# Kernel optimization log

Hardware: AMD Instinct MI355X
Metric: run time of the kernel (lower is better)

## Reference

```python
"""Hybrid autoregressive decoder trunk with parallel head groups.

Each of DEPTH layers: h = RMSNorm(x); one combined input projection of h whose
columns are partitioned among three head groups (multi-head latent attention with
decoupled rotary key, differential attention with ALiBi, RWKV-7 time mixing) plus
a SiLU gate path of the full mixing width. Each group output is multiplied by its
slice of SiLU(gate); the groups are concatenated, mapped by one output projection
and added to the residual stream. A final RMSNorm closes the trunk.

Inputs:  x (BATCH, SEQ, D_MODEL) float32, positions (SEQ,) int32, per-layer
         weights stacked on a leading DEPTH axis (RWKV value-residual weights on a
         leading DEPTH-1 axis, used by layers 1..DEPTH-1).
Output:  (BATCH, SEQ, D_MODEL).
"""
import math
import jax, jax.numpy as jnp
from jax import lax
import numpy as np

D_MODEL = 1024
BATCH = 16
SEQ = 2048
DEPTH = 2

F32 = jnp.float32
D_MIX = D_MODEL
NORM_EPS = 1e-6
Q_BLOCK = 128
MLA_HEADS = 6
MLA_NOPE = 64
MLA_ROPE = 32
MLA_V = 64
MLA_Q_RANK = 256
MLA_KV_RANK = 128
ROPE_THETA = 10000.0
MLA_W = MLA_HEADS * MLA_V
DIFF_HEADS = 4
DIFF_DH = 32
DIFF_W = DIFF_HEADS * 2 * DIFF_DH
DIFF_SUBLN_EPS = 1e-5
RW_HEADS = 6
RW_N = 64
RW_W = RW_HEADS * RW_N
RW_DECAY_RANK = 64
RW_AAA_RANK = 64
RW_MV_RANK = 32
RW_GN_EPS = 64e-5
RW_SHIFT_BASE = 3 * RW_W + RW_DECAY_RANK + RW_AAA_RANK
C_BASE = MLA_Q_RANK + MLA_KV_RANK + MLA_ROPE + 3 * DIFF_W + D_MIX + RW_SHIFT_BASE


def _split(t, sizes):
    return jnp.split(t, np.cumsum(sizes).tolist(), axis=-1)


def _rmsnorm(x, g, eps=NORM_EPS):
    xf = x.astype(F32)
    y = xf * lax.rsqrt(jnp.mean(xf * xf, axis=-1, keepdims=True) + eps) * g.astype(F32)
    return y.astype(x.dtype)


def _rope(t, positions):
    half = t.shape[-1] // 2
    inv = ROPE_THETA ** (-jnp.arange(half, dtype=F32) / half)
    ang = positions.astype(F32)[:, None] * inv[None, :]
    cos = jnp.cos(ang)[None, :, None, :]
    sin = jnp.sin(ang)[None, :, None, :]
    t = t.astype(F32)
    t1, t2 = t[..., :half], t[..., half:]
    return jnp.concatenate([t1 * cos - t2 * sin, t1 * sin + t2 * cos], axis=-1)


def _causal_mask(q0, kend):
    q_idx = q0 + jnp.arange(Q_BLOCK)
    k_idx = jnp.arange(kend)
    return k_idx[None, :] <= q_idx[:, None]


def _alibi_slopes(n):
    return 2.0 ** (-8.0 * jnp.arange(1, n + 1, dtype=F32) / n)


def _mla_branch(cq, ckv, kpe, positions, g_q, g_kv, w_uq, w_ukv):
    B, S, _ = cq.shape
    dt = cq.dtype
    q = (_rmsnorm(cq, g_q) @ w_uq).reshape(B, S, MLA_HEADS, MLA_NOPE + MLA_ROPE)
    kv = (_rmsnorm(ckv, g_kv) @ w_ukv).reshape(B, S, MLA_HEADS, MLA_NOPE + MLA_V)
    q_nope, q_pe = q[..., :MLA_NOPE], q[..., MLA_NOPE:]
    k_nope, v = kv[..., :MLA_NOPE], kv[..., MLA_NOPE:]
    q_pe = _rope(q_pe, positions)
    k_pe = jnp.broadcast_to(_rope(kpe[:, :, None, :], positions), (B, S, MLA_HEADS, MLA_ROPE))
    q = jnp.concatenate([q_nope.astype(F32), q_pe], axis=-1).transpose(0, 2, 1, 3)
    k = jnp.concatenate([k_nope.astype(F32), k_pe], axis=-1).transpose(0, 2, 1, 3)
    v = v.astype(F32).transpose(0, 2, 1, 3)
    scale = (MLA_NOPE + MLA_ROPE) ** -0.5
    outs = []
    for q0 in range(0, S, Q_BLOCK):
        kend = q0 + Q_BLOCK
        s = jnp.einsum('bhqd,bhkd->bhqk', q[:, :, q0:kend], k[:, :, :kend]) * scale
        s = jnp.where(_causal_mask(q0, kend), s, -jnp.inf)
        p = jax.nn.softmax(s, axis=-1)
        outs.append(jnp.einsum('bhqk,bhkd->bhqd', p, v[:, :, :kend]))
    o = jnp.concatenate(outs, axis=2)
    return o.transpose(0, 2, 1, 3).reshape(B, S, MLA_W).astype(dt)


def _diff_branch(q, k, v, positions, lam, g_sub, layer):
    B, S, _ = q.shape
    dt = q.dtype
    q = q.astype(F32).reshape(B, S, DIFF_HEADS, 2, DIFF_DH).transpose(0, 2, 3, 1, 4)
    k = k.astype(F32).reshape(B, S, DIFF_HEADS, 2, DIFF_DH).transpose(0, 2, 3, 1, 4)
    v = v.astype(F32).reshape(B, S, DIFF_HEADS, 2 * DIFF_DH).transpose(0, 2, 1, 3)
    lam = lam.astype(F32)
    lam_init = 0.8 - 0.6 * math.exp(-0.3 * (layer + 1))
    lam_full = jnp.exp(jnp.sum(lam[0] * lam[1])) - jnp.exp(jnp.sum(lam[2] * lam[3])) + lam_init
    slopes = _alibi_slopes(DIFF_HEADS)[None, :, None, None, None]
    pos = positions.astype(F32)
    scale = DIFF_DH ** -0.5
    outs = []
    for q0 in range(0, S, Q_BLOCK):
        kend = q0 + Q_BLOCK
        s = jnp.einsum('bhmqd,bhmkd->bhmqk', q[:, :, :, q0:kend], k[:, :, :, :kend]) * scale
        dist = jnp.abs(pos[q0:kend, None] - pos[None, :kend])
        s = s - slopes * dist
        s = jnp.where(_causal_mask(q0, kend), s, -jnp.inf)
        p = jax.nn.softmax(s, axis=-1)
        a = p[:, :, 0] - lam_full * p[:, :, 1]
        outs.append(jnp.einsum('bhqk,bhkd->bhqd', a, v[:, :, :kend]))
    o = jnp.concatenate(outs, axis=2)
    o = _rmsnorm(o, g_sub, DIFF_SUBLN_EPS) * (1.0 - lam_init)
    return o.transpose(0, 2, 1, 3).reshape(B, S, DIFF_W).astype(dt)


def _wkv7_scan(r, w, k, v, a, b):
    B, S, H, N = r.shape

    def step(state, inp):
        r_t, w_t, k_t, v_t, a_t, b_t = inp
        sa = jnp.einsum('bhvk,bhk->bhv', state, a_t)
        state = (state * w_t[:, :, None, :] + sa[..., None] * b_t[:, :, None, :]
                 + v_t[..., None] * k_t[:, :, None, :])
        return state, jnp.einsum('bhvk,bhk->bhv', state, r_t)

    xs = tuple(jnp.moveaxis(t, 1, 0) for t in (r, w, k, v, a, b))
    _, ys = lax.scan(step, jnp.zeros((B, H, N, N), F32), xs)
    return jnp.moveaxis(ys, 0, 1)


def _rwkv7_branch(p, mu, w0, w2, a0, a2, k_k, k_a, r_k, ln_w, ln_b, v_first, v0, v2):
    B, S, _ = p.shape
    dt = p.dtype
    p = p.astype(F32)
    prev = jnp.pad(p, ((0, 0), (1, 0), (0, 0)))[:, :S]
    xs = p + (prev - p) * mu.astype(F32)
    r, k, v, hw, ha, hv = _split(xs, [RW_W, RW_W, RW_W, RW_DECAY_RANK, RW_AAA_RANK])
    w = -jax.nn.softplus(-(w0 + jnp.tanh(hw) @ w2)) - 0.5
    a = jax.nn.sigmoid(a0 + ha @ a2)
    if v_first is None:
        v_first = v
    else:
        v = v + (v_first - v) * jax.nn.sigmoid(v0 + hv @ v2)
    heads = lambda t: t.reshape(B, S, RW_HEADS, RW_N)
    kk = heads(k * k_k)
    kk = kk / jnp.maximum(jnp.sqrt(jnp.sum(kk * kk, axis=-1, keepdims=True)), 1e-12)
    k = k * (1.0 + (a - 1.0) * k_a)
    r, k, v, a = heads(r), heads(k), heads(v), heads(a)
    decay = jnp.exp(-jnp.exp(heads(w)))
    y = _wkv7_scan(r, decay, k, v, -kk, kk * a)
    mean = jnp.mean(y, axis=-1, keepdims=True)
    var = jnp.mean(jnp.square(y - mean), axis=-1, keepdims=True)
    y = ((y - mean) * lax.rsqrt(var + RW_GN_EPS) * ln_w.reshape(RW_HEADS, RW_N)
         + ln_b.reshape(RW_HEADS, RW_N))
    y = y + jnp.sum(r * k * r_k, axis=-1, keepdims=True) * v
    return y.reshape(B, S, RW_W).astype(dt), v_first


def setup_inputs(seed: int = 0) -> dict:
    key = jax.random.key(seed)
    ks = iter(jax.random.split(key, 32))
    normal = lambda shape, scale: jax.random.normal(next(ks), shape, F32) * scale
    gain = lambda shape: 1.0 + normal(shape, 0.02)
    uniform = lambda shape, lo, hi: jax.random.uniform(next(ks), shape, F32, lo, hi)
    L, Lv = DEPTH, DEPTH - 1
    x = normal((BATCH, SEQ, D_MODEL), 1.0)
    offset = jax.random.randint(next(ks), (), 0, 4096, dtype=jnp.int32)
    positions = offset + jnp.arange(SEQ, dtype=jnp.int32)
    return {
        'x': x,
        'positions': positions,
        'pre_g': gain((L, D_MODEL)),
        'w_in': normal((L, D_MODEL, C_BASE), D_MODEL ** -0.5),
        'w_in_vres': normal((Lv, D_MODEL, RW_MV_RANK), D_MODEL ** -0.5),
        'w_out': normal((L, D_MIX, D_MODEL), D_MIX ** -0.5),
        'mla_gq': gain((L, MLA_Q_RANK)),
        'mla_gkv': gain((L, MLA_KV_RANK)),
        'mla_wuq': normal((L, MLA_Q_RANK, MLA_HEADS * (MLA_NOPE + MLA_ROPE)), MLA_Q_RANK ** -0.5),
        'mla_wukv': normal((L, MLA_KV_RANK, MLA_HEADS * (MLA_NOPE + MLA_V)), MLA_KV_RANK ** -0.5),
        'diff_lam': normal((L, 4, DIFF_DH), 0.1),
        'diff_gsub': gain((L, 2 * DIFF_DH)),
        'rw_mu': uniform((L, RW_SHIFT_BASE), 0.0, 1.0),
        'rw_mu_vres': uniform((Lv, RW_MV_RANK), 0.0, 1.0),
        'rw_w0': uniform((L, RW_W), -6.0, -1.0),
        'rw_w2': normal((L, RW_DECAY_RANK, RW_W), RW_DECAY_RANK ** -0.5),
        'rw_a0': normal((L, RW_W), 0.1),
        'rw_a2': normal((L, RW_AAA_RANK, RW_W), RW_AAA_RANK ** -0.5),
        'rw_v0': 1.0 + normal((Lv, RW_W), 0.1),
        'rw_v2': normal((Lv, RW_MV_RANK, RW_W), RW_MV_RANK ** -0.5),
        'rw_kk': 0.85 + normal((L, RW_W), 0.02),
        'rw_ka': gain((L, RW_W)),
        'rw_rk': normal((L, RW_HEADS, RW_N), 0.1),
        'rw_lnw': gain((L, RW_W)),
        'rw_lnb': normal((L, RW_W), 0.02),
        'final_g': gain((D_MODEL,)),
    }


def reference(x, positions, pre_g, w_in, w_in_vres, w_out, mla_gq, mla_gkv, mla_wuq, mla_wukv,
              diff_lam, diff_gsub, rw_mu, rw_mu_vres, rw_w0, rw_w2, rw_a0, rw_a2, rw_v0, rw_v2,
              rw_kk, rw_ka, rw_rk, rw_lnw, rw_lnb, final_g):
    v_first = None
    for layer in range(DEPTH):
        h = _rmsnorm(x, pre_g[layer])
        if layer == 0:
            w_comb, mu = w_in[0], rw_mu[0]
            v0, v2 = None, None
        else:
            w_comb = jnp.concatenate([w_in[layer], w_in_vres[layer - 1]], axis=1)
            mu = jnp.concatenate([rw_mu[layer], rw_mu_vres[layer - 1]], axis=0)
            v0, v2 = rw_v0[layer - 1], rw_v2[layer - 1]
        proj = h @ w_comb
        cq, ckv, kpe, dq, dk, dv, gate, rw = _split(
            proj, [MLA_Q_RANK, MLA_KV_RANK, MLA_ROPE, DIFF_W, DIFF_W, DIFF_W, D_MIX])
        o_mla = _mla_branch(cq, ckv, kpe, positions, mla_gq[layer], mla_gkv[layer],
                            mla_wuq[layer], mla_wukv[layer])
        o_diff = _diff_branch(dq, dk, dv, positions, diff_lam[layer], diff_gsub[layer], layer)
        o_rw, v_first = _rwkv7_branch(rw, mu, rw_w0[layer], rw_w2[layer], rw_a0[layer], rw_a2[layer],
                                      rw_kk[layer], rw_ka[layer], rw_rk[layer], rw_lnw[layer],
                                      rw_lnb[layer], v_first, v0, v2)
        g_mla, g_diff, g_rw = _split(gate, [MLA_W, DIFF_W])
        mixed = jnp.concatenate([o_mla * jax.nn.silu(g_mla), o_diff * jax.nn.silu(g_diff),
                                 o_rw * jax.nn.silu(g_rw)], axis=-1)
        x = x + mixed @ w_out[layer]
    return _rmsnorm(x, final_g)
```

## Files before the change

### kernel.hip

```cpp
#include <hip/hip_runtime.h>
#include <hip/hip_cooperative_groups.h>
#include <cstdio>
#include <cstdint>
namespace cg = cooperative_groups;

#ifndef PROBE
#define PROBE 0
#endif
#ifndef MK_LAUNCHES
#define MK_LAUNCHES 1
#endif

typedef unsigned short bf16_t;
typedef short bf16x8 __attribute__((ext_vector_type(8)));
typedef float f32x4 __attribute__((ext_vector_type(4)));
#define DI __device__ __forceinline__

constexpr int NB = 16, SEQ = 2048, T = NB * SEQ, DM = 1024;
constexpr int NP = 3584;
constexpr int LDPA = 1536;
constexpr int LDPB = 1728;
constexpr int NPHASE = 9;
constexpr int NTH = 256;
constexpr int NSCAN = 192, NMLA = 96 * 16, NDIFF = 64 * 32, NATT = NMLA + NDIFF;

constexpr size_t OFF_CTL = 0;
constexpr size_t OFF_TAB = 4096;
constexpr size_t SZ_WC = (size_t)NP * 1024 * 2;
constexpr size_t OFF_WC = OFF_TAB + 262144;
constexpr size_t SZ_WO = (size_t)1024 * 1024 * 2;
constexpr size_t OFF_WO = OFF_WC + 2 * SZ_WC;
constexpr size_t SZ_WUQ = (size_t)640 * 256 * 2;
constexpr size_t OFF_WUQ = OFF_WO + 2 * SZ_WO;
constexpr size_t SZ_WUKV = (size_t)768 * 128 * 2;
constexpr size_t OFF_WUKV = OFF_WUQ + 2 * SZ_WUQ;
constexpr size_t SZ_L = (size_t)384 * 64 * 2;
constexpr size_t OFF_W2 = OFF_WUKV + 2 * SZ_WUKV;
constexpr size_t OFF_A2 = OFF_W2 + 2 * SZ_L;
constexpr size_t OFF_V2 = OFF_A2 + 2 * SZ_L;
constexpr size_t OFF_R1 = OFF_V2 + SZ_L;
constexpr size_t SZ_QK = (size_t)T * 576 * 2;
constexpr size_t OFF_PA = OFF_R1 + 2 * SZ_QK;
constexpr size_t OFF_R2 = OFF_PA + (size_t)T * LDPA * 2;
constexpr size_t OFF_VTM = OFF_R2 + (size_t)T * LDPB * 2;
constexpr size_t OFF_VTD = OFF_VTM + (size_t)T * 384 * 2;
constexpr size_t SZ_SC = (size_t)T * 384 * 2;
constexpr size_t OFF_SC = OFF_VTD + (size_t)T * 256 * 2;
constexpr size_t OFF_LA = OFF_SC + 6 * SZ_SC;
constexpr size_t OFF_CU = OFF_LA + (size_t)T * 192 * 2;
constexpr size_t WS_END = OFF_CU + 2 * 4096 * 4;
static_assert(OFF_R1 % 256 == 0, "align");

struct KP { const float* in[26]; float* out; unsigned char* ws; int ph_lo, ph_hi; };

DI unsigned f2bf(float f) { unsigned u = __float_as_uint(f); return (u + 0x7fffu + ((u >> 16) & 1u)) >> 16; }
DI float bf2f(bf16_t h) { return __uint_as_float(((unsigned)h) << 16); }
DI unsigned pk2(float a, float b) { return f2bf(a) | (f2bf(b) << 16); }
DI void store4bf(bf16_t* p, f32x4 v) { uint2 u; u.x = pk2(v[0], v[1]); u.y = pk2(v[2], v[3]); *(uint2*)p = u; }
DI f32x4 up4(uint2 u) { f32x4 r; r[0] = __uint_as_float(u.x << 16); r[1] = __uint_as_float(u.x & 0xffff0000u); r[2] = __uint_as_float(u.y << 16); r[3] = __uint_as_float(u.y & 0xffff0000u); return r; }
DI f32x4 load4bf(const bf16_t* p) { return up4(*(const uint2*)p); }
DI float wave_sum(float v) {
#pragma unroll
  for (int o = 1; o < 64; o <<= 1) v += __shfl_xor(v, o);
  return v;
}
DI float ex2(float x) { return __builtin_amdgcn_exp2f(x); }
DI float fexp(float x) { return __builtin_amdgcn_exp2f(x * 1.4426950408889634f); }
DI float sigm(float x) { return 1.f / (1.f + fexp(-x)); }
DI float silu(float x) { return x / (1.f + fexp(-x)); }
template <int CTRL> DI float dppmov(float x) { return __builtin_bit_cast(float, __builtin_amdgcn_update_dpp(0, __builtin_bit_cast(int, x), CTRL, 0xF, 0xF, true)); }
DI float rowsum16(float x) {
  x += dppmov<0xB1>(x);
  x += dppmov<0x4E>(x);
  x += dppmov<0x124>(x);
  x += dppmov<0x128>(x);
  return x;
}
DI int otid() { int t = threadIdx.x; asm volatile("" : "+v"(t)); return t; }
#define MFMA16(a, b, c) __builtin_amdgcn_mfma_f32_16x16x32_bf16((a), (b), (c), 0, 0, 0)

template <int MI, class Epi>
DI void gemm_tile(unsigned char* lds, const bf16_t* __restrict__ A, int lda, const bf16_t* __restrict__ Bt, int ldb, int K, int row0, int col0, const Epi& epi) {
  constexpr int BM = 32 * MI;
  bf16_t* sA = (bf16_t*)lds;
  bf16_t* sB = sA + BM * 72;
  const int tid = otid(), lane = tid & 63, w = tid >> 6, wm = w >> 1, wn = w & 1, lr = lane & 15, g = lane >> 4;
  const int sr = tid >> 3, skc = tid & 7;
  const bf16_t* gA = A + (size_t)(row0 + sr) * lda + skc * 8;
  const bf16_t* gB = Bt + (size_t)(col0 + sr) * ldb + skc * 8;
  uint4 ra0, ra1, ra2 = {0u, 0u, 0u, 0u}, ra3 = {0u, 0u, 0u, 0u}, rb0, rb1, rb2, rb3;
#define G_LOAD(k0_) do { ra0 = *(const uint4*)(gA + (k0_)); ra1 = *(const uint4*)(gA + (size_t)32 * lda + (k0_)); \
    if (MI == 4) { ra2 = *(const uint4*)(gA + (size_t)64 * lda + (k0_)); ra3 = *(const uint4*)(gA + (size_t)96 * lda + (k0_)); } \
    rb0 = *(const uint4*)(gB + (k0_)); rb1 = *(const uint4*)(gB + (size_t)32 * ldb + (k0_)); rb2 = *(const uint4*)(gB + (size_t)64 * ldb + (k0_)); rb3 = *(const uint4*)(gB + (size_t)96 * ldb + (k0_)); } while (0)
  G_LOAD(0);
  f32x4 acc[MI][4];
#pragma unroll
  for (int mi = 0; mi < MI; ++mi)
#pragma unroll
    for (int ni = 0; ni < 4; ++ni) acc[mi][ni] = (f32x4){0.f, 0.f, 0.f, 0.f};
  const int nk = K >> 6;
  for (int kt = 0; kt < nk; ++kt) {
    __syncthreads();
    *(uint4*)(sA + sr * 72 + skc * 8) = ra0; *(uint4*)(sA + (sr + 32) * 72 + skc * 8) = ra1;
    if (MI == 4) { *(uint4*)(sA + (sr + 64) * 72 + skc * 8) = ra2; *(uint4*)(sA + (sr + 96) * 72 + skc * 8) = ra3; }
    *(uint4*)(sB + sr * 72 + skc * 8) = rb0; *(uint4*)(sB + (sr + 32) * 72 + skc * 8) = rb1; *(uint4*)(sB + (sr + 64) * 72 + skc * 8) = rb2; *(uint4*)(sB + (sr + 96) * 72 + skc * 8) = rb3;
    __syncthreads();
    if (kt + 1 < nk) G_LOAD((kt + 1) * 64);
#pragma unroll
    for (int ks = 0; ks < 2; ++ks) {
      bf16x8 af[MI], bfr[4];
#pragma unroll
      for (int mi = 0; mi < MI; ++mi) af[mi] = *(const bf16x8*)(sA + (wm * 16 * MI + mi * 16 + lr) * 72 + ks * 32 + g * 8);
#pragma unroll
      for (int ni = 0; ni < 4; ++ni) bfr[ni] = *(const bf16x8*)(sB + (wn * 64 + ni * 16 + lr) * 72 + ks * 32 + g * 8);
#pragma unroll
      for (int mi = 0; mi < MI; ++mi)
#pragma unroll
        for (int ni = 0; ni < 4; ++ni) acc[mi][ni] = MFMA16(bfr[ni], af[mi], acc[mi][ni]);
    }
  }
#pragma unroll
  for (int mi = 0; mi < MI; ++mi)
#pragma unroll
    for (int ni = 0; ni < 4; ++ni) epi(row0 + wm * 16 * MI + mi * 16 + lr, col0 + wn * 64 + ni * 16 + 4 * g, acc[mi][ni]);
#undef G_LOAD
}

struct EpiRoute {
  bf16_t* pA; bf16_t* pB; bf16_t* VtD; int ncols;
  DI void operator()(int row, int col, f32x4 v) const {
    if (col >= ncols) return;
    if (col < 416) store4bf(pB + (size_t)row * LDPB + col, v);
    else if (col < 928) store4bf(pA + (size_t)row * LDPA + (col - 416), v);
    else if (col < 1184) {
      const int c = col - 928, h = c >> 6, dv = c & 63, b = row >> 11, s = row & 2047;
      bf16_t* q = VtD + ((size_t)((b * 4 + h) * 64 + dv)) * 2048 + s;
      q[0] = (bf16_t)f2bf(v[0]); q[2048] = (bf16_t)f2bf(v[1]); q[4096] = (bf16_t)f2bf(v[2]); q[6144] = (bf16_t)f2bf(v[3]);
    }
    else if (col < 2208) store4bf(pA + (size_t)row * LDPA + 512 + (col - 1184), v);
    else store4bf(pB + (size_t)row * LDPB + 416 + (col - 2208), v);
  }
};
struct EpiQ {
  bf16_t* Qm; const float* rs; int row0;
  DI void operator()(int row, int col, f32x4 v) const {
    if (col >= 576) return;
    const float r = rs[row - row0]; v = v * r;
    store4bf(Qm + (size_t)row * 576 + col, v);
  }
};
struct EpiKV {
  bf16_t* Km; bf16_t* VtM; const float* rs; int row0;
  DI void operator()(int row, int col, f32x4 v) const {
    const float r = rs[row - row0]; v = v * r;
    const int head = col >> 7, c = col & 127;
    if (c < 64) store4bf(Km + (size_t)row * 576 + head * 96 + c, v);
    else {
      const int b = row >> 11, s = row & 2047;
      bf16_t* q = VtM + ((size_t)((b * 6 + head) * 64 + (c - 64))) * 2048 + s;
      q[0] = (bf16_t)f2bf(v[0]); q[2048] = (bf16_t)f2bf(v[1]); q[4096] = (bf16_t)f2bf(v[2]); q[6144] = (bf16_t)f2bf(v[3]);
    }
  }
};
struct EpiW {
  bf16_t* wbuf; const float* w0;
  DI void operator()(int row, int col, f32x4 v) const {
    f32x4 o;
#pragma unroll
    for (int i = 0; i < 4; ++i) { const float val = v[i] + w0[col + i]; const float wv = -__logf(1.f + fexp(-val)) - 0.5f; o[i] = -fexp(wv); }
    store4bf(wbuf + (size_t)row * 384 + col, o);
  }
};
struct EpiA {
  bf16_t* abuf; bf16_t* kbuf; const float* a0; const float* ka;
  DI void operator()(int row, int col, f32x4 v) const {
    f32x4 kr = load4bf(kbuf + (size_t)row * 384 + col), a, kn;
#pragma unroll
    for (int i = 0; i < 4; ++i) { a[i] = sigm(v[i] + a0[col + i]); kn[i] = kr[i] * (1.f + (a[i] - 1.f) * ka[col + i]); }
    store4bf(abuf + (size_t)row * 384 + col, a);
    store4bf(kbuf + (size_t)row * 384 + col, kn);
  }
};
struct EpiV {
  bf16_t* vbuf; const bf16_t* pB; const float* v0; const float* mu;
  DI void operator()(int row, int col, f32x4 v) const {
    const int s = row & 2047;
    f32x4 p = load4bf(pB + (size_t)row * LDPB + 416 + 768 + col), pr = (f32x4){0.f, 0.f, 0.f, 0.f};
    if (s > 0) pr = load4bf(pB + (size_t)(row - 1) * LDPB + 416 + 768 + col);
    f32x4 vf = load4bf(vbuf + (size_t)row * 384 + col), o;
#pragma unroll
    for (int i = 0; i < 4; ++i) { const float xv = p[i] + (pr[i] - p[i]) * mu[768 + col + i]; const float sg = sigm(v[i] + v0[col + i]); o[i] = xv + (vf[i] - xv) * sg; }
// ... 21 lines not shown
    *(uint4*)(dst + (size_t)n * Kpad + kc * 8) = o;
  }
}
DI void norm_rows_bf16(const float* x, const float* gain, bf16_t* hb, int rbeg, int rend, int gw, int ngw, int lane) {
  for (int row = rbeg + gw; row < rend; row += ngw) {
    const f32x4* xr = (const f32x4*)(x + (size_t)row * 1024) + lane;
    f32x4 v[4]; float s = 0.f;
#pragma unroll
    for (int j = 0; j < 4; ++j) { v[j] = xr[64 * j]; s += v[j][0] * v[j][0] + v[j][1] * v[j][1] + v[j][2] * v[j][2] + v[j][3] * v[j][3]; }
    const float rstd = 1.f / sqrtf(wave_sum(s) * (1.f / 1024.f) + 1e-6f);
#pragma unroll
    for (int j = 0; j < 4; ++j) { const f32x4 gg = *((const f32x4*)gain + lane + 64 * j); store4bf(hb + (size_t)row * 1024 + 4 * lane + 256 * j, v[j] * rstd * gg); }
  }
}

DI void p2_unit(unsigned char* lds, const KP& p, int l, int rt) {
  unsigned char* ws = p.ws;
  const int tid = otid(), lane = tid & 63, w = tid >> 6, row0 = rt * 64;
  bf16_t* pB = (bf16_t*)(ws + OFF_R2);
  bf16_t* Qm = (bf16_t*)(ws + OFF_R1); bf16_t* Km = Qm + (size_t)T * 576;
  bf16_t* VtM = (bf16_t*)(ws + OFF_VTM);
  bf16_t* rbuf = (bf16_t*)(ws + OFF_SC); bf16_t* kbuf = rbuf + (size_t)T * 384; bf16_t* vbuf = kbuf + (size_t)T * 384;
  bf16_t* wbuf = vbuf + (size_t)T * 384; bf16_t* kkbuf = wbuf + (size_t)T * 384; bf16_t* abuf = kkbuf + (size_t)T * 384;
  bf16_t* LA = (bf16_t*)(ws + OFF_LA);
  const float* tab = (const float*)(ws + OFF_TAB);
  float* sRq = (float*)(lds + 36864); float* sRkv = sRq + 64;
  __syncthreads();
  {
    const int r = tid >> 2, part = tid & 3; const bf16_t* pr = pB + (size_t)(row0 + r) * LDPB;
    float sq = 0.f, sk = 0.f;
#pragma unroll
    for (int j = 0; j < 16; ++j) { f32x4 v = load4bf(pr + part * 64 + j * 4); sq += v[0] * v[0] + v[1] * v[1] + v[2] * v[2] + v[3] * v[3]; }
#pragma unroll
    for (int j = 0; j < 8; ++j) { f32x4 v = load4bf(pr + 256 + part * 32 + j * 4); sk += v[0] * v[0] + v[1] * v[1] + v[2] * v[2] + v[3] * v[3]; }
    sq += __shfl_xor(sq, 1); sq += __shfl_xor(sq, 2); sk += __shfl_xor(sk, 1); sk += __shfl_xor(sk, 2);
    if (part == 0) { sRq[r] = 1.f / sqrtf(sq * (1.f / 256.f) + 1e-6f); sRkv[r] = 1.f / sqrtf(sk * (1.f / 128.f) + 1e-6f); }
  }
  {
    const float* mu = p.in[12] + l * 1280; const float* kkw = p.in[20] + l * 384;
    float mur[6], muk[6], muv_[6], kkw_[6];
#pragma unroll
    for (int h = 0; h < 6; ++h) { mur[h] = mu[h * 64 + lane]; muk[h] = mu[384 + h * 64 + lane]; muv_[h] = mu[768 + h * 64 + lane]; kkw_[h] = kkw[h * 64 + lane]; }
    for (int t = w; t < 64; t += 4) {
      const int row = row0 + t, s = row & 2047;
      const bf16_t* pc = pB + (size_t)row * LDPB + 416 + lane;
      const bf16_t* pp = (s > 0) ? pc - LDPB : pc;
      const float pm = (s > 0) ? 1.f : 0.f;
      float cr[6], ck[6], cv[6], qr[6], qk[6], qv[6];
#pragma unroll
      for (int h = 0; h < 6; ++h) { cr[h] = bf2f(pc[h * 64]); ck[h] = bf2f(pc[384 + h * 64]); cv[h] = bf2f(pc[768 + h * 64]); qr[h] = bf2f(pp[h * 64]) * pm; qk[h] = bf2f(pp[384 + h * 64]) * pm; qv[h] = bf2f(pp[768 + h * 64]) * pm; }
#pragma unroll
      for (int h = 0; h < 6; ++h) {
        const float xr = cr[h] + (qr[h] - cr[h]) * mur[h], xk = ck[h] + (qk[h] - ck[h]) * muk[h], xv = cv[h] + (qv[h] - cv[h]) * muv_[h];
        const float kv_ = xk * kkw_[h]; const float ss = wave_sum(kv_ * kv_);
        const float kk = kv_ / fmaxf(sqrtf(ss), 1e-12f);
        const size_t o = (size_t)row * 384 + h * 64 + lane;
        rbuf[o] = (bf16_t)f2bf(xr); kbuf[o] = (bf16_t)f2bf(xk); kkbuf[o] = (bf16_t)f2bf(kk);
        if (l == 0) vbuf[o] = (bf16_t)f2bf(xv);
      }
    }
    const float* muv = p.in[13];
    if (tid < 192) {
      const int j = tid; const bool act = (j < 128) || (j < 160 && l > 0);
      const int sc_ = 1152 + j;
      const float m = (j < 128) ? mu[sc_] : (j < 160 ? muv[j - 128] : 0.f);
      for (int tb = 0; tb < 64; tb += 8) {
        float a[8], bq[8];
#pragma unroll
        for (int u = 0; u < 8; ++u) {
          const int row = row0 + tb + u, s = row & 2047;
          const bf16_t* pc = pB + (size_t)row * LDPB + 416 + sc_;
          a[u] = act ? bf2f(pc[0]) : 0.f; bq[u] = (act && s > 0) ? bf2f(pc[-LDPB]) : 0.f;
        }
#pragma unroll
        for (int u = 0; u < 8; ++u) {
          float val = a[u] + (bq[u] - a[u]) * m;
          if (j < 64) val = 1.f - 2.f / (fexp(2.f * val) + 1.f);
          LA[(size_t)(row0 + tb + u) * 192 + j] = (bf16_t)f2bf(val);
        }
      }
    }
  }
  __syncthreads();
  {
    const bf16_t* WuqT = (const bf16_t*)(ws + OFF_WUQ + l * SZ_WUQ);
    const bf16_t* WukvT = (const bf16_t*)(ws + OFF_WUKV + l * SZ_WUKV);
    EpiQ eq{Qm, sRq, row0};
    for (int ct = 0; ct < 5; ++ct) gemm_tile<2>(lds, pB, LDPB, WuqT, 256, 256, row0, ct * 128, eq);
    EpiKV ek{Km, VtM, sRkv, row0};
    for (int ct = 0; ct < 6; ++ct) gemm_tile<2>(lds, pB + 256, LDPB, WukvT, 128, 128, row0, ct * 128, ek);
  }
  {
    const bf16_t* w2T = (const bf16_t*)(ws + OFF_W2 + l * SZ_L);
    const bf16_t* a2T = (const bf16_t*)(ws + OFF_A2 + l * SZ_L);
    const bf16_t* v2T = (const bf16_t*)(ws + OFF_V2);
    EpiW ew{wbuf, p.in[14] + l * 384};
    for (int ct = 0; ct < 3; ++ct) gemm_tile<2>(lds, LA, 192, w2T, 64, 64, row0, ct * 128, ew);
    EpiA ea{abuf, kbuf, p.in[16] + l * 384, p.in[21] + l * 384};
    for (int ct = 0; ct < 3; ++ct) gemm_tile<2>(lds, LA + 64, 192, a2T, 64, 64, row0, ct * 128, ea);
    if (l > 0) {
      EpiV ev{vbuf, pB, p.in[18], p.in[12] + l * 1280};
      for (int ct = 0; ct < 3; ++ct) gemm_tile<2>(lds, LA + 128, 192, v2T, 64, 64, row0, ct * 128, ev);
    }
  }
  __syncthreads();
  {
    for (int idx = tid; idx < 64 * 16; idx += NTH) {
      const int r = idx >> 4, i = idx & 15, row = row0 + r, s = row & 2047;
      const float c = tab[s * 32 + i], sn = tab[s * 32 + 16 + i];
      bf16_t* q = Qm + (size_t)row * 576 + 64;
#pragma unroll
      for (int h = 0; h < 6; ++h) { const float t1 = bf2f(q[h * 96 + i]), t2 = bf2f(q[h * 96 + 16 + i]); q[h * 96 + i] = (bf16_t)f2bf(t1 * c - t2 * sn); q[h * 96 + 16 + i] = (bf16_t)f2bf(t1 * sn + t2 * c); }
      const float k1 = bf2f(pB[(size_t)row * LDPB + 384 + i]), k2 = bf2f(pB[(size_t)row * LDPB + 400 + i]);
      const bf16_t o1 = (bf16_t)f2bf(k1 * c - k2 * sn), o2 = (bf16_t)f2bf(k1 * sn + k2 * c);
      bf16_t* kq = Km + (size_t)row * 576 + 64;
#pragma unroll
      for (int h = 0; h < 6; ++h) { kq[h * 96 + i] = o1; kq[h * 96 + 16 + i] = o2; }
    }
  }
}

// ... 112 lines not shown
#pragma unroll
          for (int ks = 0; ks < KS; ++ks) {
            const bf16x8 kf = *(const bf16x8*)(sK + (16 * kt + lr) * KW + m * 32 + ks * 32 + g * 8);
#pragma unroll
            for (int qt = 0; qt < NQT; ++qt) s[kt][qt] = MFMA16(kf, qf[m][qt][ks], s[kt][qt]);
          }
        }
#pragma unroll
        for (int kt = 0; kt < 4; ++kt)
#pragma unroll
          for (int qt = 0; qt < NQT; ++qt)
#pragma unroll
            for (int i = 0; i < 4; ++i) {
              float v = s[kt][qt][i] * sc;
              if (DIFF) { const int pki = (i == 0) ? pk[kt].x : (i == 1) ? pk[kt].y : (i == 2) ? pk[kt].z : pk[kt].w; v -= slope2 * fabsf(posq[qt] - (float)pki); }
              if (domask && (64 * j + 16 * kt + 4 * g + i > qw0 + 16 * qt + lr)) v = -INFINITY;
              s[kt][qt][i] = v;
            }
#pragma unroll
        for (int qt = 0; qt < NQT; ++qt) {
          float mx = -INFINITY;
#pragma unroll
          for (int kt = 0; kt < 4; ++kt)
#pragma unroll
            for (int i = 0; i < 4; ++i) mx = fmaxf(mx, s[kt][qt][i]);
          mx = fmaxf(mx, __shfl_xor(mx, 16)); mx = fmaxf(mx, __shfl_xor(mx, 32));
          const float mn = fmaxf(mrun[m][qt], mx), alpha = ex2(mrun[m][qt] - mn); mrun[m][qt] = mn;
          float ls = 0.f;
#pragma unroll
          for (int kt = 0; kt < 4; ++kt)
#pragma unroll
            for (int i = 0; i < 4; ++i) { const float pv = ex2(s[kt][qt][i] - mn); ls += pv; s[kt][qt][i] = pv; }
          lrun[m][qt] = lrun[m][qt] * alpha + ls;
// ... 89 lines not shown
  if (l == 0) norm_rows_bf16(p.out, p.in[2] + 1024, (bf16_t*)(ws + OFF_R1), row0, row0 + 64, w, 4, lane);
  else {
    const float* fg = p.in[25];
    for (int row = row0 + w; row < row0 + 64; row += 4) {
      f32x4* xr = (f32x4*)(p.out + (size_t)row * 1024) + lane;
      f32x4 v[4]; float s = 0.f;
#pragma unroll
      for (int j = 0; j < 4; ++j) { v[j] = xr[64 * j]; s += v[j][0] * v[j][0] + v[j][1] * v[j][1] + v[j][2] * v[j][2] + v[j][3] * v[j][3]; }
      const float rstd = 1.f / sqrtf(wave_sum(s) * (1.f / 1024.f) + 1e-6f);
#pragma unroll
      for (int j = 0; j < 4; ++j) { const f32x4 gg = *((const f32x4*)fg + lane + 64 * j); xr[64 * j] = v[j] * rstd * gg; }
    }
  }
}

DI void p3_run(unsigned char* lds, int* s_unit, const KP& p, int l) {
  unsigned char* ws = p.ws;
  const int tid = otid();
  unsigned* ctrS = (unsigned*)(ws + OFF_CTL) + 16 * (2 * l + 1);
  unsigned* ctrA = (unsigned*)(ws + OFF_CTL) + 16 * (2 * l + 2);
  unsigned* cucnt = (unsigned*)(ws + OFF_CU) + 4096 * l;
  const bf16_t* pA = (const bf16_t*)(ws + OFF_PA);
  const bf16_t* Qm = (const bf16_t*)(ws + OFF_R1); const bf16_t* Km = Qm + (size_t)T * 576;
  bf16_t* mixed = (bf16_t*)(ws + OFF_R2 + SZ_SC);
  const int* pos = (const int*)p.in[1];
  const float* lam = p.in[10] + l * 128;
  float d0 = 0.f, d1 = 0.f;
  for (int i = 0; i < 32; ++i) { d0 += lam[i] * lam[32 + i]; d1 += lam[64 + i] * lam[96 + i]; }
  const float lam_init = 0.8f - 0.6f * expf(-0.3f * (float)(l + 1));
  const float lam_full = expf(d0) - expf(d1) + lam_init;
  bool prefer_scan = false, sdone = false;
  if (tid == 0) {
    const unsigned xcc = (unsigned)__builtin_amdgcn_s_getreg((3 << 11) | 20) & 0xFu;
    const unsigned cu = (unsigned)__builtin_amdgcn_s_getreg((7 << 11) | (8 << 6) | 4) & 0xFFu;
    prefer_scan = (atomicAdd(cucnt + ((xcc << 8) | cu), 1u) == 0u);
  }
  for (;;) {
    __syncthreads();
    if (tid == 0) {
      int code = -1;
      if (prefer_scan && !sdone) { const unsigned u = atomicAdd(ctrS, 1u); if (u < (unsigned)NSCAN) code = (int)u; else sdone = true; }
      if (code < 0) { const unsigned u = atomicAdd(ctrA, 1u); if (u < (unsigned)NATT) code = NSCAN + (int)u; }
      if (code < 0 && !sdone) { const unsigned u = atomicAdd(ctrS, 1u); if (u < (unsigned)NSCAN) code = (int)u; else sdone = true; }
      *s_unit = code;
    }
    __syncthreads();
    const int u = *s_unit;
    if (u < 0) break;
    if (u < NSCAN) scan_unit(lds, p, u);
    else if (u < NSCAN + NMLA) {
      const int v = u - NSCAN, qb = 15 - v / 96, bh = v % 96, b = bh / 6, h = bh - b * 6;
      attn_unit<false>(lds, Qm + (size_t)b * 2048 * 576 + h * 96, Km + (size_t)b * 2048 * 576 + h * 96, 576, (const bf16_t*)(ws + OFF_VTM) + (size_t)bh * 64 * 2048,
                       pA, mixed, pos, qb, h, b * 2048, 0.f, 0.f, nullptr);
    } else {
      const int v = u - NSCAN - NMLA, qb = 31 - v / 64, bh = v % 64, b = bh >> 2, h = bh & 3;
      attn_unit<true>(lds, pA + (size_t)b * 2048 * LDPA + h * 64, pA + (size_t)b * 2048 * LDPA + 256 + h * 64, LDPA, (const bf16_t*)(ws + OFF_VTD) + (size_t)bh * 64 * 2048,
                      pA, mixed, pos, qb, h, b * 2048, lam_full, lam_init, p.in[11] + l * 64);
// ... 11 lines not shown
    const unsigned prev = __hip_atomic_fetch_add(bw, 1u, __ATOMIC_RELAXED, __HIP_MEMORY_SCOPE_AGENT);
    if (prev == nblk - 1u) {
      __hip_atomic_store(bw, 0u, __ATOMIC_RELAXED, __HIP_MEMORY_SCOPE_AGENT);
      __builtin_amdgcn_fence(__ATOMIC_RELEASE, "agent");
      __hip_atomic_fetch_add(bw + 64, 1u, __ATOMIC_RELAXED, __HIP_MEMORY_SCOPE_AGENT);
    } else {
      while (__hip_atomic_load(bw + 64, __ATOMIC_RELAXED, __HIP_MEMORY_SCOPE_AGENT) == g) __builtin_amdgcn_s_sleep(1);
    }
    __builtin_amdgcn_fence(__ATOMIC_ACQUIRE, "agent");
    asm volatile("s_waitcnt vmcnt(0)" ::: "memory");
  }
  __syncthreads();
}

__global__ void __launch_bounds__(NTH, 2) mk_fwd(KP p) {
  __shared__ __attribute__((aligned(16))) unsigned char lds[36864 + 1024];
  __shared__ int s_unit;
  cg::grid_group grid = cg::this_grid();
  unsigned char* ws = p.ws;
  const int tid = otid(), lane = tid & 63, w = tid >> 6;
  const int G = gridDim.x, bid = blockIdx.x;
#define RUN(k) (p.ph_lo <= (k) && (k) < p.ph_hi)
#define SEAM(k) do { if (RUN(k) && RUN((k) + 1)) { if ((k) == 0) grid.sync(); else gbar((unsigned*)(ws + OFF_CTL) + 512, (unsigned)G); } } while (0)

  if (RUN(0)) {
    const int gt = bid * NTH + tid, ngt = G * NTH;
    for (int i = gt; i < 2 * 4096; i += ngt) ((unsigned*)(ws + OFF_CU))[i] = 0u;
    for (int l = 0; l < 2; ++l) {
      bf16_t* Wc = (bf16_t*)(ws + OFF_WC + l * SZ_WC);
      if (l == 0) convT(p.in[3], 1024, 3488, Wc, 1024, NP, nullptr, gt, ngt);
      else { convT(p.in[3] + (size_t)1024 * 3488, 1024, 3488, Wc, 1024, 3488, nullptr, gt, ngt); convT(p.in[4], 1024, 32, Wc + (size_t)3488 * 1024, 1024, 96, nullptr, gt, ngt); }
      convT(p.in[5] + (size_t)l * 1024 * 1024, 1024, 1024, (bf16_t*)(ws + OFF_WO + l * SZ_WO), 1024, 1024, nullptr, gt, ngt);
      convT(p.in[8] + (size_t)l * 256 * 576, 256, 576, (bf16_t*)(ws + OFF_WUQ + l * SZ_WUQ), 256, 640, p.in[6] + l * 256, gt, ngt);
      convT(p.in[9] + (size_t)l * 128 * 768, 128, 768, (bf16_t*)(ws + OFF_WUKV + l * SZ_WUKV), 128, 768, p.in[7] + l * 128, gt, ngt);
      convT(p.in[15] + (size_t)l * 64 * 384, 64, 384, (bf16_t*)(ws + OFF_W2 + l * SZ_L), 64, 384, nullptr, gt, ngt);
      convT(p.in[17] + (size_t)l * 64 * 384, 64, 384, (bf16_t*)(ws + OFF_A2 + l * SZ_L), 64, 384, nullptr, gt, ngt);
    }
    convT(p.in[19], 32, 384, (bf16_t*)(ws + OFF_V2), 64, 384, nullptr, gt, ngt);
    {
      float* tab = (float*)(ws + OFF_TAB); const int* pos = (const int*)p.in[1];
      for (int idx = gt; idx < 2048 * 16; idx += ngt) {
        const int s = idx >> 4, i = idx & 15;
// ... 9 lines not shown
#if PROBE == 8
  for (int i = 0; i < 10; ++i) grid.sync();
#endif
#if PROBE == 6
  if (RUN(0)) { norm_rows_bf16(p.in[0], p.in[2], (bf16_t*)(ws + OFF_R1), 0, T, bid * 4 + w, G * 4, lane); grid.sync(); }
#endif
  for (int l = 0; l < 2; ++l) {
    const int pb = 1 + 4 * l;
    if (RUN(pb)) {
      EpiRoute e{(bf16_t*)(ws + OFF_PA), (bf16_t*)(ws + OFF_R2), (bf16_t*)(ws + OFF_VTD), l ? 3520 : 3488};
      const bf16_t* hb = (const bf16_t*)(ws + OFF_R1); const bf16_t* Wc = (const bf16_t*)(ws + OFF_WC + l * SZ_WC);
      for (int rep = 0; rep < ((PROBE == 1 && l == 0) ? 2 : 1); ++rep)
      for (int u = bid; u < 256 * 28; u += G) { const int rt = u / 28, ct = u - rt * 28; gemm_tile<4>(lds, hb, 1024, Wc, 1024, 1024, rt * 128, ct * 128, e); }
    }
    SEAM(pb);
    if (RUN(pb + 1)) { for (int rep = 0; rep < ((PROBE == 2 && l == 0) ? 2 : 1); ++rep) { if (rep) grid.sync(); for (int rt = bid; rt < 512; rt += G) p2_unit(lds, p, l, rt); } }
    SEAM(pb + 1);
    if (RUN(pb + 2)) {
      p3_run(lds, &s_unit, p, l);
#if PROBE == 3
      if (l == 0) { grid.sync(); for (int u = bid; u < NSCAN; u += G) { __syncthreads(); scan_unit(lds, p, u); } }
#endif
    }
    SEAM(pb + 2);
    if (RUN(pb + 3)) { for (int rep = 0; rep < ((PROBE == 5 && l == 0) ? 2 : 1); ++rep) { if (rep) grid.sync(); for (int rt = bid; rt < 512; rt += G) p4_unit(lds, p, l, rt); } }
    SEAM(pb + 3);
  }
#undef RUN
#undef SEAM
}

extern "C" void kernel_launch(void* const* d_in, const int* in_sizes, int n_in, void* d_out, int out_size, void* d_ws, size_t ws_size, hipStream_t stream) {
  static int grid = 0;
  if (grid == 0) {
    if (n_in != 26 || ws_size < WS_END) { fprintf(stderr, "kernel_launch: need 26 inputs and %zu bytes of workspace (got %d, %zu)\n", (size_t)WS_END, n_in, ws_size); grid = -1; return; }
    int dev = 0, cus = 0, per_cu = 0;
    (void)hipGetDevice(&dev);
    (void)hipDeviceGetAttribute(&cus, hipDeviceAttributeMultiprocessorCount, dev);
    (void)hipOccupancyMaxActiveBlocksPerMultiprocessor(&per_cu, (const void*)mk_fwd, NTH, 0);
    if (per_cu > 2) per_cu = 2;
    if (per_cu < 1) { fprintf(stderr, "kernel_launch: occupancy query returned %d\n", per_cu); per_cu = 1; }
    grid = cus * per_cu;
  }
  if (grid < 0) return;
  (void)hipMemsetAsync(d_ws, 0, 4096, stream);
  KP p{};
  for (int i = 0; i < 26; ++i) p.in[i] = (const float*)d_in[i];
  p.out = (float*)d_out; p.ws = (unsigned char*)d_ws;
  if (MK_LAUNCHES == 1) {
    p.ph_lo = 0; p.ph_hi = NPHASE;
    void* args[] = {&p};
    hipError_t e = hipLaunchCooperativeKernel((const void*)mk_fwd, dim3(grid), dim3(NTH), args, 0, stream);
    if (e != hipSuccess) fprintf(stderr, "cooperative launch failed: %s (grid %d)\n", hipGetErrorString(e), grid);
  } else {
    for (int k = 0; k < NPHASE; ++k) { p.ph_lo = k; p.ph_hi = k + 1; hipLaunchKernelGGL(mk_fwd, dim3(grid), dim3(NTH), 0, stream, p); }
  }
}
```

Baseline: 3.778 ms.

## Double-buffer GEMM LDS tiles, use hardware bf16 packing, and restructure phase barriers

Measured after the change: 3.641 ms. 3.6% less time.

```diff
diff --git a/kernel.hip b/kernel.hip
--- a/kernel.hip
+++ b/kernel.hip
@@ -21,6 +21,7 @@
 constexpr int LDPA = 1536;
 constexpr int LDPB = 1728;
 constexpr int NPHASE = 9;
+constexpr int LDS_BYTES = 73728 + 1024 + 1024;
 constexpr int NTH = 256;
 constexpr int NSCAN = 192, NMLA = 96 * 16, NDIFF = 64 * 32, NATT = NMLA + NDIFF;
 
@@ -48,14 +49,16 @@
 constexpr size_t OFF_SC = OFF_VTD + (size_t)T * 256 * 2;
 constexpr size_t OFF_LA = OFF_SC + 6 * SZ_SC;
 constexpr size_t OFF_CU = OFF_LA + (size_t)T * 192 * 2;
-constexpr size_t WS_END = OFF_CU + 2 * 4096 * 4;
+constexpr size_t WS_END = OFF_CU + 3 * 4096 * 4;
 static_assert(OFF_R1 % 256 == 0, "align");
 
 struct KP { const float* in[26]; float* out; unsigned char* ws; int ph_lo, ph_hi; };
 
 DI unsigned f2bf(float f) { unsigned u = __float_as_uint(f); return (u + 0x7fffu + ((u >> 16) & 1u)) >> 16; }
 DI float bf2f(bf16_t h) { return __uint_as_float(((unsigned)h) << 16); }
-DI unsigned pk2(float a, float b) { return f2bf(a) | (f2bf(b) << 16); }
+typedef __bf16 bf2v_t __attribute__((ext_vector_type(2)));
+typedef float f2v_t __attribute__((ext_vector_type(2)));
+DI unsigned pk2(float a, float b) { f2v_t f = {a, b}; return __builtin_bit_cast(unsigned, __builtin_convertvector(f, bf2v_t)); }
 DI void store4bf(bf16_t* p, f32x4 v) { uint2 u; u.x = pk2(v[0], v[1]); u.y = pk2(v[2], v[3]); *(uint2*)p = u; }
 DI f32x4 up4(uint2 u) { f32x4 r; r[0] = __uint_as_float(u.x << 16); r[1] = __uint_as_float(u.x & 0xffff0000u); r[2] = __uint_as_float(u.y << 16); r[3] = __uint_as_float(u.y & 0xffff0000u); return r; }
 DI f32x4 load4bf(const bf16_t* p) { return up4(*(const uint2*)p); }
@@ -82,8 +85,8 @@
 template <int MI, class Epi>
 DI void gemm_tile(unsigned char* lds, const bf16_t* __restrict__ A, int lda, const bf16_t* __restrict__ Bt, int ldb, int K, int row0, int col0, const Epi& epi) {
   constexpr int BM = 32 * MI;
-  bf16_t* sA = (bf16_t*)lds;
-  bf16_t* sB = sA + BM * 72;
+  constexpr int BUFE = (BM + 128) * 72;
+  bf16_t* sbase = (bf16_t*)lds;
   const int tid = otid(), lane = tid & 63, w = tid >> 6, wm = w >> 1, wn = w & 1, lr = lane & 15, g = lane >> 4;
   const int sr = tid >> 3, skc = tid & 7;
   const bf16_t* gA = A + (size_t)(row0 + sr) * lda + skc * 8;
@@ -92,20 +95,24 @@
 #define G_LOAD(k0_) do { ra0 = *(const uint4*)(gA + (k0_)); ra1 = *(const uint4*)(gA + (size_t)32 * lda + (k0_)); \
     if (MI == 4) { ra2 = *(const uint4*)(gA + (size_t)64 * lda + (k0_)); ra3 = *(const uint4*)(gA + (size_t)96 * lda + (k0_)); } \
     rb0 = *(const uint4*)(gB + (k0_)); rb1 = *(const uint4*)(gB + (size_t)32 * ldb + (k0_)); rb2 = *(const uint4*)(gB + (size_t)64 * ldb + (k0_)); rb3 = *(const uint4*)(gB + (size_t)96 * ldb + (k0_)); } while (0)
-  G_LOAD(0);
+#define G_STORE(buf_) do { bf16_t* sA_ = sbase + (buf_) * BUFE; bf16_t* sB_ = sA_ + BM * 72; \
+    *(uint4*)(sA_ + sr * 72 + skc * 8) = ra0; *(uint4*)(sA_ + (sr + 32) * 72 + skc * 8) = ra1; \
+    if (MI == 4) { *(uint4*)(sA_ + (sr + 64) * 72 + skc * 8) = ra2; *(uint4*)(sA_ + (sr + 96) * 72 + skc * 8) = ra3; } \
+    *(uint4*)(sB_ + sr * 72 + skc * 8) = rb0; *(uint4*)(sB_ + (sr + 32) * 72 + skc * 8) = rb1; *(uint4*)(sB_ + (sr + 64) * 72 + skc * 8) = rb2; *(uint4*)(sB_ + (sr + 96) * 72 + skc * 8) = rb3; } while (0)
   f32x4 acc[MI][4];
 #pragma unroll
   for (int mi = 0; mi < MI; ++mi)
 #pragma unroll
     for (int ni = 0; ni < 4; ++ni) acc[mi][ni] = (f32x4){0.f, 0.f, 0.f, 0.f};
   const int nk = K >> 6;
+  G_LOAD(0);
+  G_STORE(0);
+  if (nk > 1) G_LOAD(64);
+  __syncthreads();
   for (int kt = 0; kt < nk; ++kt) {
-    __syncthreads();
-    *(uint4*)(sA + sr * 72 + skc * 8) = ra0; *(uint4*)(sA + (sr + 32) * 72 + skc * 8) = ra1;
-    if (MI == 4) { *(uint4*)(sA + (sr + 64) * 72 + skc * 8) = ra2; *(uint4*)(sA + (sr + 96) * 72 + skc * 8) = ra3; }
-    *(uint4*)(sB + sr * 72 + skc * 8) = rb0; *(uint4*)(sB + (sr + 32) * 72 + skc * 8) = rb1; *(uint4*)(sB + (sr + 64) * 72 + skc * 8) = rb2; *(uint4*)(sB + (sr + 96) * 72 + skc * 8) = rb3;
-    __syncthreads();
-    if (kt + 1 < nk) G_LOAD((kt + 1) * 64);
+    const int cur = kt & 1;
+    if (kt + 1 < nk) { G_STORE(cur ^ 1); if (kt + 2 < nk) G_LOAD((kt + 2) * 64); }
+    const bf16_t* sA = sbase + cur * BUFE; const bf16_t* sB = sA + BM * 72;
 #pragma unroll
     for (int ks = 0; ks < 2; ++ks) {
       bf16x8 af[MI], bfr[4];
@@ -118,7 +125,9 @@
 #pragma unroll
         for (int ni = 0; ni < 4; ++ni) acc[mi][ni] = MFMA16(bfr[ni], af[mi], acc[mi][ni]);
     }
-  }
+    __syncthreads();
+  }
+#undef G_STORE
 #pragma unroll
   for (int mi = 0; mi < MI; ++mi)
 #pragma unroll
@@ -142,7 +151,7 @@
   }
 };
 struct EpiQ {
-  bf16_t* Qm; const float* rs; int row0;
+  bf16_t* __restrict__ Qm; const float* __restrict__ rs; int row0;
   DI void operator()(int row, int col, f32x4 v) const {
     if (col >= 576) return;
     const float r = rs[row - row0]; v = v * r;
@@ -150,7 +159,7 @@
   }
 };
 struct EpiKV {
-  bf16_t* Km; bf16_t* VtM; const float* rs; int row0;
+  bf16_t* __restrict__ Km; bf16_t* __restrict__ VtM; const float* __restrict__ rs; int row0;
   DI void operator()(int row, int col, f32x4 v) const {
     const float r = rs[row - row0]; v = v * r;
     const int head = col >> 7, c = col & 127;
@@ -163,7 +172,7 @@
   }
 };
 struct EpiW {
-  bf16_t* wbuf; const float* w0;
+  bf16_t* __restrict__ wbuf; const float* __restrict__ w0;
   DI void operator()(int row, int col, f32x4 v) const {
     f32x4 o;
 #pragma unroll
@@ -172,9 +181,9 @@
   }
 };
 struct EpiA {
-  bf16_t* abuf; bf16_t* kbuf; const float* a0; const float* ka;
+  bf16_t* __restrict__ abuf; bf16_t* __restrict__ kbuf; const bf16_t* __restrict__ kraw; const float* __restrict__ a0; const float* __restrict__ ka;
   DI void operator()(int row, int col, f32x4 v) const {
-    f32x4 kr = load4bf(kbuf + (size_t)row * 384 + col), a, kn;
+    f32x4 kr = load4bf(kraw + (size_t)row * 384 + col), a, kn;
 #pragma unroll
     for (int i = 0; i < 4; ++i) { a[i] = sigm(v[i] + a0[col + i]); kn[i] = kr[i] * (1.f + (a[i] - 1.f) * ka[col + i]); }
     store4bf(abuf + (size_t)row * 384 + col, a);
@@ -226,7 +235,7 @@
   }
 }
 
-DI void p2_unit(unsigned char* lds, const KP& p, int l, int rt) {
+DI void p2_unit(unsigned char* lds, const KP& p, int l, int rt, int parts = 3) {
   unsigned char* ws = p.ws;
   const int tid = otid(), lane = tid & 63, w = tid >> 6, row0 = rt * 64;
   bf16_t* pB = (bf16_t*)(ws + OFF_R2);
@@ -236,9 +245,9 @@
   bf16_t* wbuf = vbuf + (size_t)T * 384; bf16_t* kkbuf = wbuf + (size_t)T * 384; bf16_t* abuf = kkbuf + (size_t)T * 384;
   bf16_t* LA = (bf16_t*)(ws + OFF_LA);
   const float* tab = (const float*)(ws + OFF_TAB);
-  float* sRq = (float*)(lds + 36864); float* sRkv = sRq + 64;
+  float* sRq = (float*)(lds + 73728); float* sRkv = sRq + 64;
   __syncthreads();
-  {
+  if (parts & 1) {
     const int r = tid >> 2, part = tid & 3; const bf16_t* pr = pB + (size_t)(row0 + r) * LDPB;
     float sq = 0.f, sk = 0.f;
 #pragma unroll
@@ -248,7 +257,7 @@
     sq += __shfl_xor(sq, 1); sq += __shfl_xor(sq, 2); sk += __shfl_xor(sk, 1); sk += __shfl_xor(sk, 2);
     if (part == 0) { sRq[r] = 1.f / sqrtf(sq * (1.f / 256.f) + 1e-6f); sRkv[r] = 1.f / sqrtf(sk * (1.f / 128.f) + 1e-6f); }
   }
-  {
+  if (parts & 2) {
     const float* mu = p.in[12] + l * 1280; const float* kkw = p.in[20] + l * 384;
     float mur[6], muk[6], muv_[6], kkw_[6];
 #pragma unroll
@@ -267,7 +276,7 @@
         const float kv_ = xk * kkw_[h]; const float ss = wave_sum(kv_ * kv_);
         const float kk = kv_ / fmaxf(sqrtf(ss), 1e-12f);
         const size_t o = (size_t)row * 384 + h * 64 + lane;
-        rbuf[o] = (bf16_t)f2bf(xr); kbuf[o] = (bf16_t)f2bf(xk); kkbuf[o] = (bf16_t)f2bf(kk);
+        rbuf[o] = (bf16_t)f2bf(xr); wbuf[o] = (bf16_t)f2bf(xk); kkbuf[o] = (bf16_t)f2bf(kk);
         if (l == 0) vbuf[o] = (bf16_t)f2bf(xv);
       }
     }
@@ -294,7 +303,7 @@
     }
   }
   __syncthreads();
-  {
+  if (parts & 1) {
     const bf16_t* WuqT = (const bf16_t*)(ws + OFF_WUQ + l * SZ_WUQ);
     const bf16_t* WukvT = (const bf16_t*)(ws + OFF_WUKV + l * SZ_WUKV);
     EpiQ eq{Qm, sRq, row0};
@@ -302,21 +311,22 @@
     EpiKV ek{Km, VtM, sRkv, row0};
     for (int ct = 0; ct < 6; ++ct) gemm_tile<2>(lds, pB + 256, LDPB, WukvT, 128, 128, row0, ct * 128, ek);
   }
-  {
+  if (parts & 2) {
     const bf16_t* w2T = (const bf16_t*)(ws + OFF_W2 + l * SZ_L);
     const bf16_t* a2T = (const bf16_t*)(ws + OFF_A2 + l * SZ_L);
     const bf16_t* v2T = (const bf16_t*)(ws + OFF_V2);
+    EpiA ea{abuf, kbuf, wbuf, p.in[16] + l * 384, p.in[21] + l * 384};
+    for (int ct = 0; ct < 3; ++ct) gemm_tile<2>(lds, LA + 64, 192, a2T, 64, 64, row0, ct * 128, ea);
+    __syncthreads();
     EpiW ew{wbuf, p.in[14] + l * 384};
     for (int ct = 0; ct < 3; ++ct) gemm_tile<2>(lds, LA, 192, w2T, 64, 64, row0, ct * 128, ew);
-    EpiA ea{abuf, kbuf, p.in[16] + l * 384, p.in[21] + l * 384};
-    for (int ct = 0; ct < 3; ++ct) gemm_tile<2>(lds, LA + 64, 192, a2T, 64, 64, row0, ct * 128, ea);
     if (l > 0) {
       EpiV ev{vbuf, pB, p.in[18], p.in[12] + l * 1280};
       for (int ct = 0; ct < 3; ++ct) gemm_tile<2>(lds, LA + 128, 192, v2T, 64, 64, row0, ct * 128, ev);
     }
   }
   __syncthreads();
-  {
+  if (parts & 1) {
     for (int idx = tid; idx < 64 * 16; idx += NTH) {
       const int r = idx >> 4, i = idx & 15, row = row0 + r, s = row & 2047;
       const float c = tab[s * 32 + i], sn = tab[s * 32 + 16 + i];
@@ -459,9 +469,16 @@
             for (int i = 0; i < 4; ++i) {
               float v = s[kt][qt][i] * sc;
               if (DIFF) { const int pki = (i == 0) ? pk[kt].x : (i == 1) ? pk[kt].y : (i == 2) ? pk[kt].z : pk[kt].w; v -= slope2 * fabsf(posq[qt] - (float)pki); }
-              if (domask && (64 * j + 16 * kt + 4 * g + i > qw0 + 16 * qt + lr)) v = -INFINITY;
               s[kt][qt][i] = v;
             }
+        if (domask) {
+#pragma unroll
+          for (int kt = 0; kt < 4; ++kt)
+#pragma unroll
+            for (int qt = 0; qt < NQT; ++qt)
+#pragma unroll
+              for (int i = 0; i < 4; ++i) if (64 * j + 16 * kt + 4 * g + i > qw0 + 16 * qt + lr) s[kt][qt][i] = -INFINITY;
+        }
 #pragma unroll
         for (int qt = 0; qt < NQT; ++qt) {
           float mx = -INFINITY;
@@ -581,12 +598,12 @@
   }
 }
 
-DI void p3_run(unsigned char* lds, int* s_unit, const KP& p, int l) {
+DI void p3_run(unsigned char* lds, int* s_unit, const KP& p, int l, int cslot, bool do_scan, bool do_att) {
   unsigned char* ws = p.ws;
   const int tid = otid();
-  unsigned* ctrS = (unsigned*)(ws + OFF_CTL) + 16 * (2 * l + 1);
-  unsigned* ctrA = (unsigned*)(ws + OFF_CTL) + 16 * (2 * l + 2);
-  unsigned* cucnt = (unsigned*)(ws + OFF_CU) + 4096 * l;
+  unsigned* ctrS = (unsigned*)(ws + OFF_CTL) + 16 * (2 * cslot + 1);
+  unsigned* ctrA = (unsigned*)(ws + OFF_CTL) + 16 * (2 * cslot + 2);
+  unsigned* cucnt = (unsigned*)(ws + OFF_CU) + 4096 * cslot;
   const bf16_t* pA = (const bf16_t*)(ws + OFF_PA);
   const bf16_t* Qm = (const bf16_t*)(ws + OFF_R1); const bf16_t* Km = Qm + (size_t)T * 576;
   bf16_t* mixed = (bf16_t*)(ws + OFF_R2 + SZ_SC);
@@ -596,7 +613,7 @@
   for (int i = 0; i < 32; ++i) { d0 += lam[i] * lam[32 + i]; d1 += lam[64 + i] * lam[96 + i]; }
   const float lam_init = 0.8f - 0.6f * expf(-0.3f * (float)(l + 1));
   const float lam_full = expf(d0) - expf(d1) + lam_init;
-  bool prefer_scan = false, sdone = false;
+  bool prefer_scan = false, sdone = !do_scan;
   if (tid == 0) {
     const unsigned xcc = (unsigned)__builtin_amdgcn_s_getreg((3 << 11) | 20) & 0xFu;
     const unsigned cu = (unsigned)__builtin_amdgcn_s_getreg((7 << 11) | (8 << 6) | 4) & 0xFFu;
@@ -607,7 +624,7 @@
     if (tid == 0) {
       int code = -1;
       if (prefer_scan && !sdone) { const unsigned u = atomicAdd(ctrS, 1u); if (u < (unsigned)NSCAN) code = (int)u; else sdone = true; }
-      if (code < 0) { const unsigned u = atomicAdd(ctrA, 1u); if (u < (unsigned)NATT) code = NSCAN + (int)u; }
+      if (code < 0 && do_att) { const unsigned u = atomicAdd(ctrA, 1u); if (u < (unsigned)NATT) code = NSCAN + (int)u; }
       if (code < 0 && !sdone) { const unsigned u = atomicAdd(ctrS, 1u); if (u < (unsigned)NSCAN) code = (int)u; else sdone = true; }
       *s_unit = code;
     }
@@ -649,18 +666,19 @@
 }
 
 __global__ void __launch_bounds__(NTH, 2) mk_fwd(KP p) {
-  __shared__ __attribute__((aligned(16))) unsigned char lds[36864 + 1024];
-  __shared__ int s_unit;
+  extern __shared__ __attribute__((aligned(16))) unsigned char lds[];
+  int& s_unit = *(int*)(lds + 73728 + 1024);
   cg::grid_group grid = cg::this_grid();
   unsigned char* ws = p.ws;
   const int tid = otid(), lane = tid & 63, w = tid >> 6;
   const int G = gridDim.x, bid = blockIdx.x;
 #define RUN(k) (p.ph_lo <= (k) && (k) < p.ph_hi)
-#define SEAM(k) do { if (RUN(k) && RUN((k) + 1)) { if ((k) == 0) grid.sync(); else gbar((unsigned*)(ws + OFF_CTL) + 512, (unsigned)G); } } while (0)
+#define SEAM(k) do { if (RUN(k) && RUN((k) + 1)) gbar((unsigned*)(ws + OFF_CTL) + 512, (unsigned)G); } while (0)
+  if (p.ph_lo < 0) grid.sync();
 
   if (RUN(0)) {
     const int gt = bid * NTH + tid, ngt = G * NTH;
-    for (int i = gt; i < 2 * 4096; i += ngt) ((unsigned*)(ws + OFF_CU))[i] = 0u;
+    for (int i = gt; i < 3 * 4096; i += ngt) ((unsigned*)(ws + OFF_CU))[i] = 0u;
     for (int l = 0; l < 2; ++l) {
       bf16_t* Wc = (bf16_t*)(ws + OFF_WC + l * SZ_WC);
       if (l == 0) convT(p.in[3], 1024, 3488, Wc, 1024, NP, nullptr, gt, ngt);
@@ -700,12 +718,20 @@
       for (int u = bid; u < 256 * 28; u += G) { const int rt = u / 28, ct = u - rt * 28; gemm_tile<4>(lds, hb, 1024, Wc, 1024, 1024, rt * 128, ct * 128, e); }
     }
     SEAM(pb);
-    if (RUN(pb + 1)) { for (int rep = 0; rep < ((PROBE == 2 && l == 0) ? 2 : 1); ++rep) { if (rep) grid.sync(); for (int rt = bid; rt < 512; rt += G) p2_unit(lds, p, l, rt); } }
+    if (RUN(pb + 1)) { for (int rt = bid; rt < 512; rt += G) p2_unit(lds, p, l, rt);
+#if PROBE == 11 || PROBE == 12
+      if (l == 0) { gbar((unsigned*)(ws + OFF_CTL) + 512, (unsigned)G); for (int rt = bid; rt < 512; rt += G) p2_unit(lds, p, l, rt, PROBE - 10); }
+#endif
+    }
     SEAM(pb + 1);
     if (RUN(pb + 2)) {
-      p3_run(lds, &s_unit, p, l);
+      p3_run(lds, &s_unit, p, l, l, true, true);
 #if PROBE == 3
-      if (l == 0) { grid.sync(); for (int u = bid; u < NSCAN; u += G) { __syncthreads(); scan_unit(lds, p, u); } }
+      if (l == 0) { grid.sync(); p3_run(lds, &s_unit, p, l, 2, true, false); }
+#elif PROBE == 9
+      if (l == 0) { grid.sync(); p3_run(lds, &s_unit, p, l, 2, true, true); }
+#elif PROBE == 10
+      if (l == 0) { grid.sync(); p3_run(lds, &s_unit, p, l, 2, false, true); }
 #endif
     }
     SEAM(pb + 2);
@@ -723,7 +749,8 @@
     int dev = 0, cus = 0, per_cu = 0;
     (void)hipGetDevice(&dev);
     (void)hipDeviceGetAttribute(&cus, hipDeviceAttributeMultiprocessorCount, dev);
-    (void)hipOccupancyMaxActiveBlocksPerMultiprocessor(&per_cu, (const void*)mk_fwd, NTH, 0);
+    (void)hipFuncSetAttribute((const void*)mk_fwd, hipFuncAttributeMaxDynamicSharedMemorySize, LDS_BYTES);
+    (void)hipOccupancyMaxActiveBlocksPerMultiprocessor(&per_cu, (const void*)mk_fwd, NTH, LDS_BYTES);
     if (per_cu > 2) per_cu = 2;
     if (per_cu < 1) { fprintf(stderr, "kernel_launch: occupancy query returned %d\n", per_cu); per_cu = 1; }
     grid = cus * per_cu;
@@ -736,9 +763,9 @@
   if (MK_LAUNCHES == 1) {
     p.ph_lo = 0; p.ph_hi = NPHASE;
     void* args[] = {&p};
-    hipError_t e = hipLaunchCooperativeKernel((const void*)mk_fwd, dim3(grid), dim3(NTH), args, 0, stream);
+    hipError_t e = hipLaunchCooperativeKernel((const void*)mk_fwd, dim3(grid), dim3(NTH), args, LDS_BYTES, stream);
     if (e != hipSuccess) fprintf(stderr, "cooperative launch failed: %s (grid %d)\n", hipGetErrorString(e), grid);
   } else {
-    for (int k = 0; k < NPHASE; ++k) { p.ph_lo = k; p.ph_hi = k + 1; hipLaunchKernelGGL(mk_fwd, dim3(grid), dim3(NTH), 0, stream, p); }
-  }
-}
+    for (int k = 0; k < NPHASE; ++k) { p.ph_lo = k; p.ph_hi = k + 1; hipLaunchKernelGGL(mk_fwd, dim3(grid), dim3(NTH), LDS_BYTES, stream, p); }
+  }
+}
```
